# Kernel optimization log

Hardware: AMD Instinct MI355X
Metric: run time of the kernel (lower is better)

## Reference

```python
"""One inference step of a 2-layer interleaved hybrid decoder: HGRN2 (layer 0) / chunked gMLP (layer 1).

Each layer is a single widened mixer sub-layer with DeepNorm post-LayerNorm:
    x <- LayerNorm(ALPHA * x + mixer(x)),  ALPHA = (2*DEPTH)**0.25.
Layer i uses mixer (i mod 2): 0 -> HGRN2 gated linear recurrence with state expansion,
1 -> chunked (128-position) causal spatial-gating MLP.

Inputs:
  x_prompt   (BATCH, SEQ, D_MODEL)           new sequences, positions 0..SEQ-1
  x_sample   (DEC_BATCH, DEC_SEQ, D_MODEL)   new tokens at positions PAST_LEN..PAST_LEN+DEC_SEQ-1
  state_hgrn (N_A_LAYERS, DEC_BATCH, N_HEADS_A, HEAD_K, HEAD_V)  recurrent HGRN2 state after PAST_LEN tokens
  weights (see setup_inputs)
Outputs (tuple):
  y_prompt          (BATCH, SEQ, D_MODEL)
  y_sample          (DEC_BATCH, DEC_SEQ, D_MODEL)
  new_hgrn_prompt   (N_A_LAYERS, BATCH, N_HEADS_A, HEAD_K, HEAD_V)      final HGRN2 state of the prompts
  new_hgrn_sample   (N_A_LAYERS, DEC_BATCH, N_HEADS_A, HEAD_K, HEAD_V)  updated HGRN2 state of the samples
  new_chunk_v_sample(N_B_LAYERS, DEC_BATCH, DEC_SEQ, E_B)             normalised v rows opening a new 128-chunk
"""
import jax, jax.numpy as jnp
from jax import lax

D_MODEL = 1024
BATCH = 8
SEQ = 2048
DEPTH = 2
DEC_BATCH = 128
DEC_SEQ = 4

EXPAND = 2
E_A = EXPAND * D_MODEL
HEAD_K = 128
N_HEADS_A = E_A // HEAD_K
HEAD_V = E_A // N_HEADS_A
CHUNK_A = 64
E_B = EXPAND * D_MODEL
CHUNK_B = 128
GROUP_B = 128
N_GROUPS_B = E_B // GROUP_B
N_A_LAYERS = (DEPTH + 1) // 2
N_B_LAYERS = DEPTH // 2
ALPHA = (2 * DEPTH) ** 0.25
BETA = (8 * DEPTH) ** -0.25
LN_EPS = 1e-5


def layer_norm(x, g, b):
    xf = x.astype(jnp.float32)
    mu = jnp.mean(xf, axis=-1, keepdims=True)
    var = jnp.mean(jnp.square(xf - mu), axis=-1, keepdims=True)
    y = (xf - mu) * lax.rsqrt(var + LN_EPS) * g.astype(jnp.float32) + b.astype(jnp.float32)
    return y.astype(x.dtype)


def hgrn2_recurrence(q, log_f, v, s0):
    """S_t = diag(f_t) S_{t-1} + (1 - f_t) v_t^T ; o_t = S_t^T q_t, evaluated chunkwise (exact per token).
    q, log_f: (B, L, H, K); v: (B, L, H, V); s0: (B, H, K, V). Returns o (B, L, H, V), S_L (B, H, K, V)."""
    bsz, seq_len, n_heads, _ = q.shape
    pad = (-seq_len) % CHUNK_A
    n_chunks = (seq_len + pad) // CHUNK_A

    def to_chunks(t):
        t = jnp.pad(t.astype(jnp.float32), ((0, 0), (0, pad), (0, 0), (0, 0)))
        return t.reshape(bsz, n_chunks, CHUNK_A, n_heads, t.shape[-1]).transpose(1, 0, 3, 2, 4)

    qc, lfc, vc = to_chunks(q), to_chunks(log_f), to_chunks(v)
    causal = jnp.tril(jnp.ones((CHUNK_A, CHUNK_A), dtype=bool))

    def step(s, inp):
        qn, lfn, vn = inp
        kn = -jnp.expm1(lfn)
        cum = jnp.cumsum(lfn, axis=2)
        cum_last = cum[:, :, -1:, :]
        q_dec = qn * jnp.exp(cum)
        k_inv = kn * jnp.exp(-cum)
        scores = jnp.where(causal, jnp.einsum('bhtk,bhsk->bhts', q_dec, k_inv), 0.0)
        o = jnp.einsum('bhts,bhsv->bhtv', scores, vn) + jnp.einsum('bhtk,bhkv->bhtv', q_dec, s)
        k_end = kn * jnp.exp(cum_last - cum)
        s_new = jnp.exp(cum_last[:, :, 0, :])[..., None] * s + jnp.einsum('bhsk,bhsv->bhkv', k_end, vn)
        return s_new, o

    s_final, o = lax.scan(step, s0.astype(jnp.float32), (qc, lfc, vc))
    o = o.transpose(1, 0, 3, 2, 4).reshape(bsz, n_chunks * CHUNK_A, n_heads, -1)[:, :seq_len]
    return o, s_final


def hgrn2_branch(x, s0, w_in, lb, gnorm, w_out):
    """x: (B, L, D); s0: (B, H, K, V); lb: (H*K,) forget lower bound. Returns (B, L, D), new state."""
    bsz, seq_len, _ = x.shape
    proj = x @ w_in
    q, f_logit, i_in, gate = jnp.split(proj, 4, axis=-1)
    q = jax.nn.silu(q).reshape(bsz, seq_len, N_HEADS_A, HEAD_K)
    log_f = jnp.logaddexp(jnp.log(lb), jnp.log1p(-lb) + jax.nn.log_sigmoid(f_logit.astype(jnp.float32)))
    log_f = log_f.reshape(bsz, seq_len, N_HEADS_A, HEAD_K)
    v = i_in.reshape(bsz, seq_len, N_HEADS_A, HEAD_V)
    o, s_new = hgrn2_recurrence(q, log_f, v, s0)
    o = o * lax.rsqrt(jnp.mean(jnp.square(o), axis=-1, keepdims=True) + LN_EPS)
    o = o * gnorm.astype(jnp.float32).reshape(N_HEADS_A, HEAD_V)
    o = o.reshape(bsz, seq_len, E_A).astype(x.dtype) * jax.nn.silu(gate)
    return o @ w_out, s_new.astype(s0.dtype)


def chunk_gmlp_branch(x, w_in, lnv_g, lnv_b, w_s, b_s, w_out):
    """Chunked causal spatial gating: u * (tril(W_s) v + b) * silu(z); chunks of CHUNK_B start at positions
    that are multiples of 128. x: (B, L, D). Returns (B, L, D) and the normalised v rows (B, L, E_B)."""
    bsz, seq_len, _ = x.shape
    proj = x @ w_in
    u, v = jnp.split(jax.nn.gelu(proj[..., :2 * E_B]), 2, axis=-1)
    z = proj[..., 2 * E_B:]
    v = layer_norm(v, lnv_g, lnv_b)
    pad = (-seq_len) % CHUNK_B
    n_chunks = (seq_len + pad) // CHUNK_B
    vc = jnp.pad(v, ((0, 0), (0, pad), (0, 0))).reshape(bsz, n_chunks, CHUNK_B, N_GROUPS_B, GROUP_B)
    w_causal = jnp.where(jnp.tril(jnp.ones((CHUNK_B, CHUNK_B), dtype=bool)), w_s, 0.0)
    mixed = jnp.einsum('gts,bnsgc->bntgc', w_causal, vc) + b_s.T[None, None, :, :, None]
    mixed = mixed.reshape(bsz, n_chunks * CHUNK_B, E_B)[:, :seq_len]
    out = u * mixed * jax.nn.silu(z)
    return out @ w_out, v


def setup_inputs(seed: int = 0) -> dict:
    key = jax.random.key(seed)
    ks = jax.random.split(key, 16)
    nrm = jax.random.normal
    f32 = jnp.float32
    return {
        "x_prompt": nrm(ks[0], (BATCH, SEQ, D_MODEL), f32),
        "x_sample": nrm(ks[1], (DEC_BATCH, DEC_SEQ, D_MODEL), f32),
        "state_hgrn": 0.5 * nrm(ks[2], (N_A_LAYERS, DEC_BATCH, N_HEADS_A, HEAD_K, HEAD_V), f32),
        "w_in_a": nrm(ks[3], (N_A_LAYERS, D_MODEL, 4 * E_A), f32) * D_MODEL ** -0.5,
        "lb_logits_a": 0.1 * nrm(ks[4], (N_A_LAYERS + 1, N_HEADS_A * HEAD_K), f32),
        "gnorm_a": 1.0 + 0.02 * nrm(ks[5], (N_A_LAYERS, E_A), f32),
        "w_out_a": nrm(ks[6], (N_A_LAYERS, E_A, D_MODEL), f32) * (E_A ** -0.5 * BETA),
        "w_in_b": nrm(ks[7], (N_B_LAYERS, D_MODEL, 3 * E_B), f32) * D_MODEL ** -0.5,
        "lnv_g_b": 1.0 + 0.02 * nrm(ks[8], (N_B_LAYERS, E_B), f32),
        "lnv_b_b": 0.02 * nrm(ks[9], (N_B_LAYERS, E_B), f32),
        "w_s_b": nrm(ks[10], (N_B_LAYERS, N_GROUPS_B, CHUNK_B, CHUNK_B), f32) * CHUNK_B ** -0.5,
        "b_s_b": 1.0 + 0.02 * nrm(ks[11], (N_B_LAYERS, N_GROUPS_B, CHUNK_B), f32),
        "w_out_b": nrm(ks[12], (N_B_LAYERS, E_B, D_MODEL), f32) * (E_B ** -0.5 * BETA),
        "ln_g": 1.0 + 0.02 * nrm(ks[13], (DEPTH, D_MODEL), f32),
        "ln_b": 0.02 * nrm(ks[14], (DEPTH, D_MODEL), f32),
    }


def reference(x_prompt, x_sample, state_hgrn, w_in_a, lb_logits_a, gnorm_a, w_out_a, w_in_b, lnv_g_b,
              lnv_b_b, w_s_b, b_s_b, w_out_b, ln_g, ln_b):
    lb_all = jnp.cumsum(jax.nn.softmax(lb_logits_a.astype(jnp.float32), axis=0), axis=0)
    hp, hs = x_prompt, x_sample
    hgrn_prompt, hgrn_sample, chunk_v_sample = [], [], []
    for layer in range(DEPTH):
        j = layer // 2
        if layer % 2 == 0:
            s_zero = jnp.zeros((hp.shape[0], N_HEADS_A, HEAD_K, HEAD_V), state_hgrn.dtype)
            dp, sp = hgrn2_branch(hp, s_zero, w_in_a[j], lb_all[j], gnorm_a[j], w_out_a[j])
            ds, ss = hgrn2_branch(hs, state_hgrn[j], w_in_a[j], lb_all[j], gnorm_a[j], w_out_a[j])
            hgrn_prompt.append(sp)
            hgrn_sample.append(ss)
        else:
            dp, _ = chunk_gmlp_branch(hp, w_in_b[j], lnv_g_b[j], lnv_b_b[j], w_s_b[j], b_s_b[j], w_out_b[j])
            ds, vs = chunk_gmlp_branch(hs, w_in_b[j], lnv_g_b[j], lnv_b_b[j], w_s_b[j], b_s_b[j], w_out_b[j])
            chunk_v_sample.append(vs)
        hp = layer_norm(ALPHA * hp + dp, ln_g[layer], ln_b[layer])
        hs = layer_norm(ALPHA * hs + ds, ln_g[layer], ln_b[layer])
    return (hp, hs, jnp.stack(hgrn_prompt), jnp.stack(hgrn_sample), jnp.stack(chunk_v_sample))
```

## Files before the change

kernel.hip:

```cpp
#include <hip/hip_runtime.h>
#include <hip/hip_cooperative_groups.h>
#include <cstdio>
#include <cstdint>
namespace cg = cooperative_groups;
#define MK_MULTI 0
namespace pg8 {
#define PG8_LAS __attribute__((address_space(3)))
typedef unsigned short bf16_t;
typedef short bf16x8 __attribute__((ext_vector_type(8)));
typedef float f32x4 __attribute__((ext_vector_type(4)));
typedef unsigned u32x4 __attribute__((ext_vector_type(4)));
constexpr int BM = 256, BK = 64, HALF = 128, HTB = HALF * BK * 2  , STAGE_BYTES = 8 * HTB, NXCD = 8, WGM = 8;

__host__ __device__ __forceinline__ int lds_byte(int r, int c) { const int st = (r >> 4) * 2 + (c >> 5), rr = r & 15, cc = c & 31, ob = rr * 64 + cc * 2; return st * 1024 + (ob ^ (((ob >> 9) & 1) << 5)); }
__host__ __device__ __forceinline__ void stage_rc(int b, int& R, int& C) { const int st = b / 1024, sb = b % 1024, swz = sb ^ (((sb >> 9) & 1) << 5); R = (st >> 1) * 16 + swz / 64; C = (st & 1) * 32 + (swz % 64) / 2; }
__host__ __device__ __forceinline__ int perm32(int rho) { const int n = rho >> 4, i = rho & 15; return 8 * (i >> 2) + 4 * n + (i & 3); }

struct Unit { int pm, pn; };
struct Gemm { const bf16_t* A; const bf16_t* Bt; int M, N, K; int nt = 0; };

struct StaticOrder {
    int nM, nN, nwg, G, c;
    __host__ __device__ void init(int M, int N, int G_, int c_) { nM = M / BM; nN = N / BM; nwg = nM * nN; G = G_; c = c_; }
    __host__ __device__ bool next(int i, Unit& u) const {
// ... 326 lines not shown
        if ((++sp & 255u) == 0u) { if (xb_ld(&bar[XB_TMO])) break; if (sp > XB_SPIN_CAP) { atomicAdd(&bar[XB_TMO], 1u); break; } }
    }
    nloc = mine > 0u ? mine : 1u; nx = cnt > 0u ? cnt : 1u;
}

__device__ __forceinline__ void xcd_barrier(const XcdBarrier& b) {
    asm volatile("s_waitcnt vmcnt(0)" ::: "memory");
    __syncthreads();
    if (threadIdx.x == 0) {
        unsigned* bar = b.bar;
        __builtin_amdgcn_s_waitcnt(0);
        unsigned nloc = b.st[0], nx = b.st[1];
        if (nloc == 0u) { xcd_barrier_complete(bar, b.x, nloc, nx); b.st[0] = nloc; b.st[1] = nx; }
        const unsigned old = xb_add(&bar[XB_XSUB(b.x)], 1u);
        const unsigned gen = old / nloc;
        if (old + 1u == (gen + 1u) * nloc) {
            __builtin_amdgcn_fence(__ATOMIC_RELEASE, "agent");
            asm volatile("s_waitcnt vmcnt(0)" ::: "memory");
            const unsigned og = xb_add(&bar[XB_TOP], 1u);
            const unsigned tg = og / nx;
            if (og + 1u == (tg + 1u) * nx) xb_add(&bar[XB_TOPGEN], 1u);
            else XB_SPIN(xb_ld(&bar[XB_TOPGEN]) == tg, bar);
            __builtin_amdgcn_fence(__ATOMIC_ACQUIRE, "agent");
            xb_add(&bar[XB_XGEN(b.x)], 1u);
            asm volatile("s_waitcnt vmcnt(0)" ::: "memory");
        } else {
            XB_SPIN(xb_ld(&bar[XB_XGEN(b.x)]) == gen, bar);
            __builtin_amdgcn_fence(__ATOMIC_ACQUIRE, "agent");
            asm volatile("s_waitcnt vmcnt(0)" ::: "memory");
        }
    }
    __syncthreads();
}

struct Ptrs {
    const float *xp, *xs, *state, *w_in_a, *lb_logits, *gnorm, *w_out_a, *w_in_b, *lnv_g, *lnv_b, *w_s, *b_s, *w_out_b, *ln_g, *ln_b;
    float* out; unsigned char* ws;
};

__device__ __forceinline__ void p0_prologue(const Ptrs& P, LAS unsigned char* lds) {
    const int tid = threadIdx.x, lane = tid & 63, wave = __builtin_amdgcn_readfirstlane(tid >> 6);
    LAS float* scr = (LAS float*)(lds + wave * 16384);
    const int gw = blockIdx.x * 8 + wave, NGW = gridDim.x * 8;
    constexpr int I_A = (DM / 64) * (4 * EA / 32), I_OA = (EA / 64) * (DM / 32), I_B = (DM / 64) * (3 * EA / 32), I_OB = I_OA, NITEMS = I_A + I_OA + I_B + I_OB;
    for (int it = gw; it < NITEMS; it += NGW) {
        int r = it;
        if (r < I_A) { p0_transpose_item(P.w_in_a, DM, 4 * EA, (bf16*)(P.ws + WS_WINA), scr, r, lane); continue; } r -= I_A;
        if (r < I_OA) { p0_transpose_item(P.w_out_a, EA, DM, (bf16*)(P.ws + WS_WOUTA), scr, r, lane); continue; } r -= I_OA;
        if (r < I_B) { p0_transpose_item(P.w_in_b, DM, 3 * EA, (bf16*)(P.ws + WS_WINB), scr, r, lane, true); continue; } r -= I_B;
        p0_transpose_item(P.w_out_b, EA, DM, (bf16*)(P.ws + WS_WOUTB), scr, r, lane);
    }
    const size_t gtid = (size_t)blockIdx.x * 512 + tid, GT = (size_t)gridDim.x * 512;
    {
        const f32x4* xp4 = (const f32x4*)P.xp; const f32x4* xs4 = (const f32x4*)P.xs; v2u* xb = (v2u*)(P.ws + WS_XB);
        constexpr size_t NP4 = (size_t)MP * DM / 4, NT4 = (size_t)MT * DM / 4;
        for (size_t q = gtid; q < NT4; q += 4 * GT) { f32x4 v[4];
#pragma unroll
            for (int k = 0; k < 4; ++k) { size_t qq = q + k * GT; qq = qq < NT4 ? qq : NT4 - 1; v[k] = __builtin_nontemporal_load(qq < NP4 ? xp4 + qq : xs4 + (qq - NP4)); }
#pragma unroll
            for (int k = 0; k < 4; ++k) { const size_t qq = q + k * GT; if (qq < NT4) { v2u o; o.x = pkbf(v[k].x, v[k].y); o.y = pkbf(v[k].z, v[k].w); xb[qq] = o; } } }
    }
    {
        const f32x4* w4 = (const f32x4*)P.w_s; v2u* wb = (v2u*)(P.ws + WS_WSB);
        for (size_t q = gtid; q < (size_t)16 * 128 * 128 / 4; q += GT) { const int e = (int)(q * 4), s = e & 127, t = (e >> 7) & 127; const f32x4 v = w4[q];
            v2u o; o.x = pkbf(s <= t ? v.x : 0.f, s + 1 <= t ? v.y : 0.f); o.y = pkbf(s + 2 <= t ? v.z : 0.f, s + 3 <= t ? v.w : 0.f); wb[q] = o; }
    }
    if (gtid < 2048) { float* lb = (float*)(P.ws + WS_LB); lb[gtid] = 1.0f / (1.0f + expf(P.lb_logits[2048 + gtid] - P.lb_logits[gtid])); }
    if (gtid < 4) { ((unsigned*)(P.ws + WS_CTL))[64 * gtid] = 0u; }
}

struct OneUnit {
    pg8::Unit u0;
    __device__ __forceinline__ bool next(int i, pg8::Unit& u) const { if (i != 0) return false; u = u0; return true; }
    __device__ __forceinline__ void a_ready(const pg8::Unit&) const {}
    __device__ __forceinline__ void done(const pg8::Unit&) const {}
};
template <bool FINAL, int NR, bool PARTS = false>
__device__ __forceinline__ void ln_rows(const Ptrs& P, const f32x4* g4, const f32x4* b4, int mbase, int mstride, int mend, int lane) {
    const bf16* D = (const bf16*)(P.ws + WS_D); bf16* H1B = (bf16*)(P.ws + WS_XB);
    f32x4 v[NR][4]; float s[NR];
#pragma unroll
    for (int k = 0; k < NR; ++k) { int m = mbase + k * mstride; m = m < mend ? m : mend - 1;
        f32x4 x[4];
        if (FINAL) { const v2u* h4 = (const v2u*)(H1B + (size_t)m * DM);
#pragma unroll
            for (int j = 0; j < 4; ++j) { const v2u r = __builtin_nontemporal_load(h4 + 64 * j + lane); x[j].x = bf_lo(r.x); x[j].y = bf_hi(r.x); x[j].z = bf_lo(r.y); x[j].w = bf_hi(r.y); } }
        else { const f32x4* x4 = (const f32x4*)(m < MP ? P.xp + (size_t)m * DM : P.xs + (size_t)(m - MP) * DM);
#pragma unroll
            for (int j = 0; j < 4; ++j) x[j] = __builtin_nontemporal_load(x4 + 64 * j + lane); }
        if (PARTS) { const f32x4* d4 = (const f32x4*)(P.ws + WS_DP) + (size_t)(m - MP) * (DM / 4);
#pragma unroll
            for (int j = 0; j < 4; ++j) v[k][j] = x[j] * ALPHA + ((d4[64 * j + lane] + d4[64 * j + lane + 512 * DM / 4]) + (d4[64 * j + lane + 2 * 512 * DM / 4] + d4[64 * j + lane + 3 * 512 * DM / 4])); }
        else { const v2u* d4 = (const v2u*)(D + (size_t)m * DM);
#pragma unroll
            for (int j = 0; j < 4; ++j) { const v2u r = __builtin_nontemporal_load(d4 + 64 * j + lane); f32x4 d; d.x = bf_lo(r.x); d.y = bf_hi(r.x); d.z = bf_lo(r.y); d.w = bf_hi(r.y); v[k][j] = x[j] * ALPHA + d; } } }
#pragma unroll
    for (int k = 0; k < NR; ++k) { s[k] = 0.f;
#pragma unroll
        for (int j = 0; j < 4; ++j) s[k] += (v[k][j].x + v[k][j].y) + (v[k][j].z + v[k][j].w); }
#pragma unroll
    for (int o = 1; o < 64; o <<= 1) {
#pragma unroll
        for (int k = 0; k < NR; ++k) s[k] += __shfl_xor(s[k], o); }
#pragma unroll
    for (int k = 0; k < NR; ++k) { const float mean = s[k] * (1.0f / DM); s[k] = 0.f;
#pragma unroll
        for (int j = 0; j < 4; ++j) { v[k][j] = v[k][j] - mean; s[k] += (v[k][j].x * v[k][j].x + v[k][j].y * v[k][j].y) + (v[k][j].z * v[k][j].z + v[k][j].w * v[k][j].w); } }
#pragma unroll
    for (int o = 1; o < 64; o <<= 1) {
#pragma unroll
        for (int k = 0; k < NR; ++k) s[k] += __shfl_xor(s[k], o); }
#pragma unroll
    for (int j = 0; j < 4; ++j) { const f32x4 gg = g4[64 * j + lane], bb = b4[64 * j + lane];
#pragma unroll
        for (int k = 0; k < NR; ++k) { const int m = mbase + k * mstride; if (m < mend) { const float rstd = __builtin_amdgcn_rsqf(s[k] * (1.0f / DM) + LN_EPS); const f32x4 y = v[k][j] * rstd * gg + bb;
            if (FINAL) { __builtin_nontemporal_store(y, (f32x4*)(P.out + OUT_Y + (size_t)m * DM) + 64 * j + lane); }
            else { v2u o; o.x = pkbf(y.x, y.y); o.y = pkbf(y.z, y.w); ((v2u*)(H1B + (size_t)m * DM))[64 * j + lane] = o; } } } }
}
template <bool FINAL>
__device__ __forceinline__ void ln_phase(const Ptrs& P, LAS unsigned char* lds, int layer) {
    const int tid = threadIdx.x, lane = tid & 63, wave = tid >> 6;
    const int G = (int)gridDim.x, bx = (int)blockIdx.x;
    const f32x4* g4 = (const f32x4*)(P.ln_g + layer * DM); const f32x4* b4 = (const f32x4*)(P.ln_b + layer * DM);
    if (G <= 32) {
        for (int m = bx * 8 + wave; m < MT; m += G * 8) ln_rows<FINAL, 1>(P, g4, b4, m, 0, MT, lane);
        return;
    }
    if (bx < 32) {
        unsigned* cnt = (unsigned*)(P.ws + WS_CTL) + 64 * (2 + layer);
        const int unit = bx >> 2, ks = bx & 3;
        pg8::Gemm g{(const bf16*)(P.ws + WS_O) + ks * 512, (const bf16*)(P.ws + (FINAL ? WS_WOUTB : WS_WOUTA)) + ks * 512, MT, DM, EA, 8};
        OneUnit S; S.u0.pm = MP / 256 + (unit >> 2); S.u0.pn = unit & 3;
        pg8::EpiF32 E{(float*)(P.ws + WS_DP) + (size_t)ks * 512 * DM - (size_t)MP * DM, DM};
        pg8::gemm_phase<pg8::EpiF32, OneUnit, true, true>(lds, g, S, E);
        asm volatile("s_waitcnt vmcnt(0)" ::: "memory");
        __syncthreads();
        if (tid == 0) {
            __builtin_amdgcn_fence(__ATOMIC_RELEASE, "agent"); asm volatile("s_waitcnt vmcnt(0)" ::: "memory");
            __hip_atomic_fetch_add(cnt, 1u, __ATOMIC_RELAXED, __HIP_MEMORY_SCOPE_AGENT);
            while (__hip_atomic_load(cnt, __ATOMIC_RELAXED, __HIP_MEMORY_SCOPE_AGENT) < 32u) __builtin_amdgcn_s_sleep(4);
            __builtin_amdgcn_fence(__ATOMIC_ACQUIRE, "agent"); asm volatile("s_waitcnt vmcnt(0)" ::: "memory");
        }
        __syncthreads();
        __builtin_amdgcn_fence(__ATOMIC_ACQUIRE, "agent");
        ln_rows<FINAL, 2, true>(P, g4, b4, MP + bx * 16 + wave * 2, 1, MT, lane);
    } else {
        const int nw = (G - 32) * 8;
        for (int m = (bx - 32) * 8 + wave; m < MP; m += 3 * nw) ln_rows<FINAL, 3>(P, g4, b4, m, nw, MP, lane);
    }
}

#define MFMA16(a, b, c) __builtin_amdgcn_mfma_f32_16x16x32_bf16((a), (b), (c), 0, 0, 0)
__device__ __forceinline__ void hgrn_unit(LAS unsigned char* lds, const bf16* Q, const bf16* LF, const bf16* V, const bf16* G, bf16* O, const float* gnorm,
                                          int m0, int h, float* s_out) {
    const int tid = threadIdx.x, lane = tid & 63, wid = __builtin_amdgcn_readfirstlane(tid >> 6);
    const int i = lane & 15, g = lane >> 4, wq = wid & 3, hc = h * 128;
    constexpr int SQ = 136, SK = 72, nch = 32;
    LAS unsigned char* QD = lds; LAS unsigned char* KI = lds + 17408; LAS unsigned char* KET = lds + 34816; LAS unsigned char* VT = lds + 53248; LAS unsigned char* ST = lds + 71680;
    LAS float* DEC = (LAS float*)(lds + 106496); LAS float* GN = (LAS float*)(lds + 111104);
    if (tid < 128) GN[tid] = gnorm[hc + tid];
    if (wid < 4) {
        const int t0 = 16 * wid;
        v2u gq_n[8], gq_c[8], po[8];
        const bf16* gp = G + ((size_t)h * MT + (size_t)(m0 + t0 + i)) * 128 + 4 * g;
        bf16* orow = O + (size_t)(m0 + t0 + i) * 2048 + hc + 4 * g;
        bf16* prow = orow;
#define LOAD_GATE(nn) do { const int nc_ = (nn) < nch ? (nn) : nch - 1; const bf16* gb_ = gp + (size_t)nc_ * 8192; \
        _Pragma("unroll") for (int vt = 0; vt < 8; ++vt) gq_n[vt] = __builtin_nontemporal_load((const v2u*)(gb_ + 16 * vt)); } while (0)
#define STORE_PREV() do { _Pragma("unroll") for (int vt = 0; vt < 8; ++vt) *(v2u*)(prow + 16 * vt) = po[vt]; } while (0)
        LOAD_GATE(0);
        const size_t pfo = ((size_t)h * MT + (size_t)(m0 + t0 + (lane >> 4))) * 128 + 8 * (lane & 15);
        const bf16* pfq = Q + pfo; const bf16* pfl = LF + pfo; const bf16* pfv = V + pfo;
        v4u pf[12]; unsigned pfx = 0u;
#pragma unroll
        for (int j = 0; j < 12; ++j) pf[j] = (v4u){0u, 0u, 0u, 0u};
        for (int n = 0; n < nch; ++n) {
            int i_ = i, g_ = g; asm volatile("" : "+v"(i_), "+v"(g_));
#pragma unroll
            for (int vt = 0; vt < 8; ++vt) gq_c[vt] = gq_n[vt];
#pragma unroll
            for (int j = 0; j < 12; ++j) pfx ^= (pf[j].x ^ pf[j].y) ^ (pf[j].z ^ pf[j].w);
            { const int nc_ = (n + 2) < nch ? (n + 2) : nch - 1; const size_t co_ = (size_t)nc_ * 8192;
#pragma unroll
              for (int j = 0; j < 4; ++j) { pf[j] = *(const v4u*)(pfq + co_ + (size_t)j * 4 * 128); pf[4 + j] = *(const v4u*)(pfl + co_ + (size_t)j * 4 * 128); pf[8 + j] = *(const v4u*)(pfv + co_ + (size_t)j * 4 * 128); } }
            if (n > 0) STORE_PREV();
            LOAD_GATE(n + 1);
            __syncthreads();
            {
                bf16x8 bq[4];
#pragma unroll
                for (int kk = 0; kk < 4; ++kk) bq[kk] = *(const LAS bf16x8*)(QD + ((t0 + i_) * SQ + 32 * kk + 8 * g_) * 2);
                bf16x8 pc[2];
                {
                    f32x4 sT[4];
#pragma unroll
                    for (int st = 0; st < 4; ++st) {
                        f32x4 a4 = (f32x4){0.f, 0.f, 0.f, 0.f};
#pragma unroll
                        for (int kk = 0; kk < 4; ++kk) { const bf16x8 a = *(const LAS bf16x8*)(KI + ((16 * st + i_) * SQ + 32 * kk + 8 * g_) * 2); a4 = MFMA16(a, bq[kk], a4); }
#pragma unroll
                        for (int r = 0; r < 4; ++r) if (16 * st + 4 * g_ + r > t0 + i_) a4[r] = 0.f;
                        sT[st] = a4;
                    }
#pragma unroll
                    for (int c = 0; c < 2; ++c) { v4u w; w.x = pkbf(sT[2 * c][0], sT[2 * c][1]); w.y = pkbf(sT[2 * c][2], sT[2 * c][3]); w.z = pkbf(sT[2 * c + 1][0], sT[2 * c + 1][1]); w.w = pkbf(sT[2 * c + 1][2], sT[2 * c + 1][3]);
                        pc[c] = __builtin_bit_cast(bf16x8, w); }
                }
                f32x4 oa[8]; float ss = 0.f;
#pragma unroll
                for (int vt = 0; vt < 8; ++vt) {
                    f32x4 acc = (f32x4){0.f, 0.f, 0.f, 0.f};
#pragma unroll
                    for (int c = 0; c < 2; ++c) {
                        const v2u lo = *(const LAS v2u*)(VT + ((16 * vt + i_) * SK + 32 * c + 4 * g_) * 2), hi = *(const LAS v2u*)(VT + ((16 * vt + i_) * SK + 32 * c + 16 + 4 * g_) * 2);
                        v4u w; w.x = lo.x; w.y = lo.y; w.z = hi.x; w.w = hi.y; acc = MFMA16(__builtin_bit_cast(bf16x8, w), pc[c], acc); }
#pragma unroll
                    for (int kk = 0; kk < 4; ++kk) { const bf16x8 a = *(const LAS bf16x8*)(ST + ((16 * vt + i_) * SQ + 32 * kk + 8 * g_) * 2); acc = MFMA16(a, bq[kk], acc); }
                    oa[vt] = acc; ss += (acc[0] * acc[0] + acc[1] * acc[1]) + (acc[2] * acc[2] + acc[3] * acc[3]);
                }
                ss += __shfl_xor(ss, 16); ss += __shfl_xor(ss, 32);
                const float sc = __builtin_amdgcn_rsqf(ss * (1.0f / 128.0f) + LN_EPS);
#pragma unroll
                for (int vt = 0; vt < 8; ++vt) { const v2u gg = gq_c[vt]; const f32x4 gn = *(const LAS f32x4*)(GN + 16 * vt + 4 * g_) * sc;
                    po[vt].x = pkbf(oa[vt][0] * gn[0] * bf_lo(gg.x), oa[vt][1] * gn[1] * bf_hi(gg.x)); po[vt].y = pkbf(oa[vt][2] * gn[2] * bf_lo(gg.y), oa[vt][3] * gn[3] * bf_hi(gg.y)); }
                prow = orow + (size_t)n * (64 * 2048);
            }
            __syncthreads();
        }
        STORE_PREV();
        if (pfx == 0x9e3779b9u && lane == 77) *(unsigned*)(O) = pfx;
#undef STORE_PREV
#undef LOAD_GATE
    } else {
        const int cp = i, rg = g, c0 = 32 * wq + 2 * cp;
        const size_t pofs = ((size_t)h * MT + (size_t)(m0 + 16 * rg)) * 128 + c0;
        const bf16* qp = Q + pofs; const bf16* lp = LF + pofs; const bf16* vp = V + pofs;
        unsigned rq[16], rl[16], rv[16];
        unsigned sq[16], sk[16], ske0[8], ske1[8]; float det0, det1;
#define LOAD_RAW(nn) do { const int nc_ = (nn) < nch ? (nn) : nch - 1; const bf16* qb_ = qp + (size_t)nc_ * 8192; const bf16* lb_ = lp + (size_t)nc_ * 8192; const bf16* vb_ = vp + (size_t)nc_ * 8192; \
        _Pragma("unroll") for (int r = 0; r < 16; ++r) { rl[r] = *(const unsigned*)(lb_ + r * 128); rq[r] = *(const unsigned*)(qb_ + r * 128); } (void)vb_; } while (0)
#define LOAD_V(nn) do { const int nc_ = (nn) < nch ? (nn) : nch - 1; const bf16* vb_ = vp + (size_t)nc_ * 8192; _Pragma("unroll") for (int r = 0; r < 16; ++r) rv[r] = *(const unsigned*)(vb_ + r * 128); } while (0)
#define PREP_REGS() do { \
        float su0 = 0.f, su1 = 0.f; \
        _Pragma("unroll") for (int r = 0; r < 16; ++r) { const f16x2 hh = __builtin_bit_cast(f16x2, rl[r]); su0 += (float)hh.x; su1 += (float)hh.y; } \
        float off0 = 0.f, off1 = 0.f, tot0 = 0.f, tot1 = 0.f; \
        _Pragma("unroll") for (int j = 0; j < 4; ++j) { const float a_ = __shfl(su0, cpx + 16 * j), b_ = __shfl(su1, cpx + 16 * j); if (j < rgx) { off0 += a_; off1 += b_; } tot0 += a_; tot1 += b_; } \
        const float et0 = __expf(tot0), et1 = __expf(tot1); float p0 = __expf(off0), p1 = __expf(off1); det0 = et0; det1 = et1; \
        float kp0 = 0.f, kp1 = 0.f; \
        _Pragma("unroll") for (int r = 0; r < 16; ++r) { const f16x2 hh = __builtin_bit_cast(f16x2, rl[r]); const float f0 = __expf((float)hh.x), f1 = __expf((float)hh.y); \
            p0 *= f0; p1 *= f1; \
            const float ki0 = (1.0f - f0) * __builtin_amdgcn_rcpf(p0), ki1 = (1.0f - f1) * __builtin_amdgcn_rcpf(p1); const float ke0 = ki0 * et0, ke1 = ki1 * et1; \
            sq[r] = pkbf(bf_lo(rq[r]) * p0, bf_hi(rq[r]) * p1); sk[r] = pkbf(ki0, ki1); \
            if (r & 1) { ske0[r >> 1] = pkbf(kp0, ke0); ske1[r >> 1] = pkbf(kp1, ke1); } \
            kp0 = ke0; kp1 = ke1; } } while (0)
#define DUMP_REGS() do { \
        _Pragma("unroll") for (int r = 0; r < 16; ++r) { *(LAS unsigned*)(QD + ((16 * rgx + r) * SQ + c0x) * 2) = sq[r]; *(LAS unsigned*)(KI + ((16 * rgx + r) * SQ + c0x) * 2) = sk[r]; } \
        { v4u w_; w_.x = ske0[0]; w_.y = ske0[1]; w_.z = ske0[2]; w_.w = ske0[3]; *(LAS v4u*)(KET + (c0x * SK + 16 * rgx) * 2) = w_; w_.x = ske0[4]; w_.y = ske0[5]; w_.z = ske0[6]; w_.w = ske0[7]; *(LAS v4u*)(KET + (c0x * SK + 16 * rgx + 8) * 2) = w_; \
          w_.x = ske1[0]; w_.y = ske1[1]; w_.z = ske1[2]; w_.w = ske1[3]; *(LAS v4u*)(KET + ((c0x + 1) * SK + 16 * rgx) * 2) = w_; w_.x = ske1[4]; w_.y = ske1[5]; w_.z = ske1[6]; w_.w = ske1[7]; *(LAS v4u*)(KET + ((c0x + 1) * SK + 16 * rgx + 8) * 2) = w_; \
          _Pragma("unroll") for (int hh_ = 0; hh_ < 2; ++hh_) { \
            w_.x = (rv[8 * hh_ + 0] & 0xffffu) | (rv[8 * hh_ + 1] << 16); w_.y = (rv[8 * hh_ + 2] & 0xffffu) | (rv[8 * hh_ + 3] << 16); w_.z = (rv[8 * hh_ + 4] & 0xffffu) | (rv[8 * hh_ + 5] << 16); w_.w = (rv[8 * hh_ + 6] & 0xffffu) | (rv[8 * hh_ + 7] << 16); \
            *(LAS v4u*)(VT + (c0x * SK + 16 * rgx + 8 * hh_) * 2) = w_; \
            w_.x = (rv[8 * hh_ + 0] >> 16) | (rv[8 * hh_ + 1] & 0xffff0000u); w_.y = (rv[8 * hh_ + 2] >> 16) | (rv[8 * hh_ + 3] & 0xffff0000u); w_.z = (rv[8 * hh_ + 4] >> 16) | (rv[8 * hh_ + 5] & 0xffff0000u); w_.w = (rv[8 * hh_ + 6] >> 16) | (rv[8 * hh_ + 7] & 0xffff0000u); \
            *(LAS v4u*)(VT + ((c0x + 1) * SK + 16 * rgx + 8 * hh_) * 2) = w_; } } \
        if (rgx == 0) { f32x2 p_; p_.x = det0; p_.y = det1; *(LAS f32x2*)(DEC + c0x) = p_; } } while (0)
        f32x4 S[8][2];
#define WRITE_ST() do { _Pragma("unroll") for (int kt = 0; kt < 8; ++kt) _Pragma("unroll") for (int j = 0; j < 2; ++j) { v2u w_; w_.x = pkbf(S[kt][j][0], S[kt][j][1]); w_.y = pkbf(S[kt][j][2], S[kt][j][3]); \
        *(LAS v2u*)(ST + ((16 * (2 * wq + j) + i) * SQ + 16 * kt + 4 * g) * 2) = w_; } } while (0)
#pragma unroll
        for (int kt = 0; kt < 8; ++kt)
#pragma unroll
            for (int j = 0; j < 2; ++j) S[kt][j] = (f32x4){0.f, 0.f, 0.f, 0.f};
        LOAD_RAW(0); LOAD_V(0);
        WRITE_ST();
        { const int cpx = cp, rgx = rg, c0x = c0; PREP_REGS(); (void)c0x; }
        LOAD_RAW(1);
        for (int n = 0; n < nch; ++n) {
            int i_ = i, g_ = g; asm volatile("" : "+v"(i_), "+v"(g_));
            const int cpx = i_, rgx = g_, c0x = 32 * wq + 2 * i_;
            DUMP_REGS();
            asm volatile("" ::: "memory");
            LOAD_V(n + 1);
            __syncthreads();
            {
                bf16x8 bv[2][2];
#pragma unroll
                for (int j = 0; j < 2; ++j)
#pragma unroll
                    for (int c = 0; c < 2; ++c) bv[j][c] = *(const LAS bf16x8*)(VT + ((16 * (2 * wq + j) + i_) * SK + 32 * c + 8 * g_) * 2);
#pragma unroll
                for (int kt = 0; kt < 8; ++kt) {
                    const f32x4 d = *(const LAS f32x4*)(DEC + 16 * kt + 4 * g_);
                    const bf16x8 a0 = *(const LAS bf16x8*)(KET + ((16 * kt + i_) * SK + 8 * g_) * 2), a1 = *(const LAS bf16x8*)(KET + ((16 * kt + i_) * SK + 32 + 8 * g_) * 2);
#pragma unroll
                    for (int j = 0; j < 2; ++j) { f32x4 acc = S[kt][j] * d; acc = MFMA16(a0, bv[j][0], acc); acc = MFMA16(a1, bv[j][1], acc); S[kt][j] = acc; }
                }
            }
            PREP_REGS();
            LOAD_RAW(n + 2);
            __syncthreads();
            WRITE_ST();
        }
        {
            float* op = s_out + (4 * g) * 128 + 32 * wq + i;
#pragma unroll
            for (int kt = 0; kt < 8; ++kt) {
#pragma unroll
                for (int j = 0; j < 2; ++j)
#pragma unroll
                    for (int r = 0; r < 4; ++r) __builtin_nontemporal_store(S[kt][j][r], op + r * 128 + 16 * j);
                op += 2048; asm volatile("" : "+v"(op));
            }
        }
#undef WRITE_ST
#undef DUMP_REGS
#undef PREP_REGS
#undef LOAD_RAW
#undef LOAD_V
    }
}

__device__ __forceinline__ void hgrn_sample_units(LAS unsigned char* lds, const bf16* Q, const bf16* LF, const bf16* V, const bf16* G, bf16* O, const float* gnorm,
                                                  const float* state, float* out_hs, int su0, int stride) {
    const int tid = threadIdx.x, lane = tid & 63, wid = tid >> 6, kr = tid >> 5, vc = tid & 31;
    LAS float* SQv = (LAS float*)lds; LAS float* SFv = SQv + 512; LAS float* SKv = SQv + 1024; LAS float* SVv = SQv + 1536; LAS float* RED = SQv + 2048;
    if (su0 >= 2048) return;
    f32x4 S[8], Sn[8]; unsigned short nq, nl, nv;
    const int tt = tid >> 7, tk = tid & 127;
#define SU_LOAD(su_) do { const int b_ = (su_) >> 4, h_ = (su_) & 15; const f32x4* sp_ = (const f32x4*)(state + (size_t)(su_) * 16384 + kr * 128 + 4 * vc); \
        _Pragma("unroll") for (int p = 0; p < 8; ++p) Sn[p] = __builtin_nontemporal_load(sp_ + p * 512); \
        const size_t idx_ = ((size_t)h_ * MT + (size_t)(MP + 4 * b_ + tt)) * 128 + tk; nq = Q[idx_]; nl = LF[idx_]; nv = V[idx_]; } while (0)
    SU_LOAD(su0);
    for (int su = su0; su < 2048; su += stride) {
        const int b = su >> 4, h = su & 15;
#pragma unroll
        for (int p = 0; p < 8; ++p) S[p] = Sn[p];
        { const float q = __builtin_bit_cast(float, (unsigned)nq << 16), v = __builtin_bit_cast(float, (unsigned)nv << 16);
          const float f = __expf((float)__builtin_bit_cast(_Float16, nl));
          SQv[tid] = q; SFv[tid] = f; SKv[tid] = 1.0f - f; SVv[tid] = v; }
        { const int sn = (su + stride) < 2048 ? (su + stride) : su; SU_LOAD(sn); }
        __syncthreads();
        f32x4 o[4];
#pragma unroll
        for (int t = 0; t < 4; ++t) {
            const f32x4 vv = *(const LAS f32x4*)(SVv + t * 128 + 4 * vc); f32x4 acc = (f32x4){0.f, 0.f, 0.f, 0.f};
#pragma unroll
            for (int p = 0; p < 8; ++p) { const int k = t * 128 + kr + 16 * p; const float f = SFv[k], kn = SKv[k], q = SQv[k]; S[p] = S[p] * f + vv * kn; acc += S[p] * q; }
            o[t] = acc;
        }
        { f32x4* op = (f32x4*)(out_hs + (size_t)su * 16384 + kr * 128 + 4 * vc);
#pragma unroll
          for (int p = 0; p < 8; ++p) __builtin_nontemporal_store(S[p], op + p * 512); }
#pragma unroll
        for (int t = 0; t < 4; ++t) { o[t].x += __shfl_xor(o[t].x, 32); o[t].y += __shfl_xor(o[t].y, 32); o[t].z += __shfl_xor(o[t].z, 32); o[t].w += __shfl_xor(o[t].w, 32); }
        if (lane < 32) {
#pragma unroll
            for (int t = 0; t < 4; ++t) *(LAS f32x4*)(RED + (wid * 4 + t) * 128 + 4 * vc) = o[t];
        }
        __syncthreads();
        if (wid < 4) {
            const int t = wid; float a0 = 0.f, a1 = 0.f;
#pragma unroll
            for (int w2 = 0; w2 < 8; ++w2) { a0 += RED[(w2 * 4 + t) * 128 + lane]; a1 += RED[(w2 * 4 + t) * 128 + lane + 64]; }
            const float ss = wave_sum(a0 * a0 + a1 * a1); const float sc = __builtin_amdgcn_rsqf(ss * (1.0f / 128.0f) + LN_EPS);
            const int row = MP + 4 * b + t; const size_t gi = ((size_t)h * MT + (size_t)row) * 128;
            const float g0 = __builtin_bit_cast(float, (unsigned)G[gi + lane] << 16), g1 = __builtin_bit_cast(float, (unsigned)G[gi + lane + 64] << 16);
            bf16* orow = O + (size_t)row * 2048 + h * 128;
            orow[lane] = (bf16)(pkbf(a0 * sc * gnorm[h * 128 + lane] * g0, 0.f) & 0xffffu); orow[lane + 64] = (bf16)(pkbf(a1 * sc * gnorm[h * 128 + lane + 64] * g1, 0.f) & 0xffffu);
        }
        __syncthreads();
    }
#undef SU_LOAD
}

__device__ __forceinline__ void hgrn_phase(const Ptrs& P, LAS unsigned char* lds, int ctr_idx) {
    const bf16* Q = (const bf16*)(P.ws + WS_Q); const bf16* LF = (const bf16*)(P.ws + WS_LF); const bf16* V = (const bf16*)(P.ws + WS_V); const bf16* G = (const bf16*)(P.ws + WS_G);
    bf16* O = (bf16*)(P.ws + WS_O);
    const int Gd = (int)gridDim.x, bx = (int)blockIdx.x;
    const bool split = Gd > 128;
    if (!split || bx < 128) {
        for (int pu = bx; pu < 128; pu += (split ? 128 : Gd)) {
#ifdef PROBE_P2MODE
            if (ctr_idx == 1 && PROBE_P2MODE == 2) break;
#endif
            hgrn_unit(lds, Q, LF, V, G, O, P.gnorm, (pu >> 4) * 2048, pu & 15, P.out + OUT_HP + (size_t)pu * 16384); }
    }
    if (!split || bx >= 128) {
        const int sid = split ? bx - 128 : bx, ns = split ? Gd - 128 : Gd;
        if (split) {
            if (sid < 64 && Gd >= 192) {
                pg8::Gemm g{(const bf16*)(P.ws + WS_XB), (const bf16*)(P.ws + WS_WINA), MT, 4 * EA, DM};
                OneUnit S; S.u0.pm = MP / 256 + (sid >> 5); S.u0.pn = sid & 31;
                pg8::EpiHgrnIn E{(bf16*)(P.ws + WS_Q), (const float*)(P.ws + WS_LB)};
                pg8::gemm_phase<pg8::EpiHgrnIn, OneUnit, true, true>(lds, g, S, E);
            }
            unsigned* cnt = (unsigned*)(P.ws + WS_CTL) + 64;
            asm volatile("s_waitcnt vmcnt(0)" ::: "memory");
            __syncthreads();
            if (threadIdx.x == 0) {
                __builtin_amdgcn_fence(__ATOMIC_RELEASE, "agent"); asm volatile("s_waitcnt vmcnt(0)" ::: "memory");
                __hip_atomic_fetch_add(cnt, 1u, __ATOMIC_RELAXED, __HIP_MEMORY_SCOPE_AGENT);
                while (__hip_atomic_load(cnt, __ATOMIC_RELAXED, __HIP_MEMORY_SCOPE_AGENT) < (unsigned)ns) __builtin_amdgcn_s_sleep(4);
                __builtin_amdgcn_fence(__ATOMIC_ACQUIRE, "agent"); asm volatile("s_waitcnt vmcnt(0)" ::: "memory");
            }
            __syncthreads();
            __builtin_amdgcn_fence(__ATOMIC_ACQUIRE, "agent");
        }
        hgrn_sample_units(lds, Q, LF, V, G, O, P.gnorm, P.state, P.out + OUT_HS, sid, ns);
    }
    (void)ctr_idx;
}

__device__ __forceinline__ void gate_phase(const Ptrs& P, LAS unsigned char* lds) {
    const int tid = threadIdx.x, lane = tid & 63, wid = __builtin_amdgcn_readfirstlane(tid >> 6);
    const int i = lane & 15, g = lane >> 4;
    constexpr int SW = 136;
    const bf16* U = (const bf16*)(P.ws + WS_U); const bf16* Vb = (const bf16*)(P.ws + WS_VB); bf16* GT = (bf16*)(P.ws + WS_O);
    const float* part = (const float*)(P.ws + WS_PART); const bf16* WSB = (const bf16*)(P.ws + WS_WSB);
    LAS unsigned char* WT = lds; LAS unsigned char* VNT = lds + 34816; LAS f32x2* STT = (LAS f32x2*)(lds + 69632);
    int cur_grp = -1;
    for (int u = blockIdx.x; u < 2048; u += gridDim.x) {
        const int grp = u & 15, m0 = (u >> 4) * 128;
        v2u uq[8]; float bq_[8];
        { const size_t og0 = ((size_t)grp * MT + (size_t)(m0 + i)) * 128 + 16 * wid + 4 * g;
#pragma unroll
          for (int tt = 0; tt < 8; ++tt) { uq[tt] = __builtin_nontemporal_load((const v2u*)(U + og0 + (size_t)tt * 16 * 128)); bq_[tt] = P.b_s[grp * 128 + 16 * tt + i]; } }
        __syncthreads();
        if (grp != cur_grp) {
#pragma unroll
            for (int it = 0; it < 4; ++it) { const int idx = tid + 512 * it, row = idx >> 4, c16 = idx & 15;
                *(LAS v4u*)(WT + (row * SW) * 2 + c16 * 16) = *(const v4u*)(WSB + (size_t)grp * 16384 + row * 128 + c16 * 8); }
            cur_grp = grp;
        }
        unsigned vraw[16];
#pragma unroll
        for (int r = 0; r < 16; ++r) vraw[r] = __builtin_nontemporal_load((const unsigned*)(Vb + ((size_t)grp * MT + (size_t)(m0 + 16 * wid + r)) * 128 + 2 * lane));
        if (tid < 128) { const f32x2* pr = (const f32x2*)(part + (size_t)(m0 + tid) * 64); float s = 0.f, ss = 0.f;
#pragma unroll
            for (int j = 0; j < 32; ++j) { const f32x2 p = pr[j]; s += p.x; ss += p.y; }
            const float mean = s * (1.0f / 2048.0f), var = ss * (1.0f / 2048.0f) - mean * mean; f32x2 o; o.x = mean; o.y = 1.0f / sqrtf(var + LN_EPS); STT[tid] = o; }
        __syncthreads();
        {
            const int c0 = grp * 128 + 2 * lane; const float g0 = P.lnv_g[c0], g1 = P.lnv_g[c0 + 1], b0 = P.lnv_b[c0], b1 = P.lnv_b[c0 + 1];
            float y0[16], y1[16];
#pragma unroll
            for (int r = 0; r < 16; ++r) { const int row = 16 * wid + r; const unsigned raw = vraw[r]; const f32x2 st = STT[row];
                y0[r] = (bf_lo(raw) - st.x) * st.y * g0 + b0; y1[r] = (bf_hi(raw) - st.x) * st.y * g1 + b1; }
#pragma unroll
            for (int hh = 0; hh < 2; ++hh) { v4u w0, w1;
                w0.x = pkbf(y0[8 * hh + 0], y0[8 * hh + 1]); w0.y = pkbf(y0[8 * hh + 2], y0[8 * hh + 3]); w0.z = pkbf(y0[8 * hh + 4], y0[8 * hh + 5]); w0.w = pkbf(y0[8 * hh + 6], y0[8 * hh + 7]);
                w1.x = pkbf(y1[8 * hh + 0], y1[8 * hh + 1]); w1.y = pkbf(y1[8 * hh + 2], y1[8 * hh + 3]); w1.z = pkbf(y1[8 * hh + 4], y1[8 * hh + 5]); w1.w = pkbf(y1[8 * hh + 6], y1[8 * hh + 7]);
                *(LAS v4u*)(VNT + ((2 * lane) * SW + 16 * wid + 8 * hh) * 2) = w0; *(LAS v4u*)(VNT + ((2 * lane + 1) * SW + 16 * wid + 8 * hh) * 2) = w1; }
        }
        __syncthreads();
        {
            bf16x8 av[4];
#pragma unroll
            for (int kk = 0; kk < 4; ++kk) av[kk] = *(const LAS bf16x8*)(VNT + ((16 * wid + i) * SW + 32 * kk + 8 * g) * 2);
#pragma unroll
            for (int tt = 0; tt < 8; ++tt) {
                f32x4 acc = (f32x4){0.f, 0.f, 0.f, 0.f};
#pragma unroll
                for (int kk = 0; kk < 4; ++kk) if (kk <= (tt >> 1)) { const bf16x8 b = *(const LAS bf16x8*)(WT + ((16 * tt + i) * SW + 32 * kk + 8 * g) * 2); acc = MFMA16(av[kk], b, acc); }
                const int t = 16 * tt + i; const float bias = bq_[tt];
                const size_t off = (size_t)(m0 + t) * 2048 + grp * 128 + 16 * wid + 4 * g;
                const v2u uu = uq[tt];
                v2u w; w.x = pkbf(bf_lo(uu.x) * (acc[0] + bias), bf_hi(uu.x) * (acc[1] + bias));
                w.y = pkbf(bf_lo(uu.y) * (acc[2] + bias), bf_hi(uu.y) * (acc[3] + bias));
                *(v2u*)(GT + off) = w;
            }
        }
    }
    for (int sb = (int)gridDim.x - 1 - (int)blockIdx.x; sb < 128; sb += gridDim.x) {
        __syncthreads();
        const int mrow = MP + 4 * sb;
        if (tid < 4) { const f32x2* pr = (const f32x2*)(part + (size_t)(mrow + tid) * 64); float s = 0.f, ss = 0.f;
            for (int j = 0; j < 32; ++j) { const f32x2 p = pr[j]; s += p.x; ss += p.y; }
            const float mean = s * (1.0f / 2048.0f), var = ss * (1.0f / 2048.0f) - mean * mean; f32x2 o; o.x = mean; o.y = 1.0f / sqrtf(var + LN_EPS); STT[tid] = o; }
        __syncthreads();
        const int c = 4 * tid, grp = c >> 7;
        const f32x4 lg = *(const f32x4*)(P.lnv_g + c), lb = *(const f32x4*)(P.lnv_b + c);
        f32x4 vn[4];
#pragma unroll
        for (int t = 0; t < 4; ++t) { const v2u raw = *(const v2u*)(Vb + ((size_t)grp * MT + (size_t)(mrow + t)) * 128 + (c & 127)); const f32x2 st = STT[t];
            f32x4 x; x.x = bf_lo(raw.x); x.y = bf_hi(raw.x); x.z = bf_lo(raw.y); x.w = bf_hi(raw.y);
            vn[t] = (x - st.x) * st.y * lg + lb;
            __builtin_nontemporal_store(vn[t], (f32x4*)(P.out + OUT_CV + (size_t)(4 * sb + t) * 2048 + c)); }
#pragma unroll
        for (int t = 0; t < 4; ++t) { const float bias = P.b_s[grp * 128 + t]; f32x4 mx = (f32x4){bias, bias, bias, bias};
#pragma unroll
            for (int s = 0; s < 4; ++s) if (s <= t) mx += vn[s] * P.w_s[(size_t)grp * 16384 + t * 128 + s];
            const size_t off = (size_t)(mrow + t) * 2048 + c; const size_t offg = ((size_t)grp * MT + (size_t)(mrow + t)) * 128 + (c & 127); const v2u uu = *(const v2u*)(U + offg);
            v2u w; w.x = pkbf(bf_lo(uu.x) * mx.x, bf_hi(uu.x) * mx.y); w.y = pkbf(bf_lo(uu.y) * mx.z, bf_hi(uu.y) * mx.w);
            *(v2u*)(GT + off) = w; }
    }
}

struct Args { const float* in[15]; float* out; unsigned char* ws; int ph_lo, ph_hi; };
__global__ void __launch_bounds__(512, 2) mk_fwd(Args a) {
    extern __shared__ __attribute__((aligned(16))) unsigned char lds_raw[];
    LAS unsigned char* lds = (LAS unsigned char*)lds_raw;
    Ptrs P;
    P.xp = a.in[0]; P.xs = a.in[1]; P.state = a.in[2]; P.w_in_a = a.in[3]; P.lb_logits = a.in[4]; P.gnorm = a.in[5]; P.w_out_a = a.in[6]; P.w_in_b = a.in[7];
    P.lnv_g = a.in[8]; P.lnv_b = a.in[9]; P.w_s = a.in[10]; P.b_s = a.in[11]; P.w_out_b = a.in[12]; P.ln_g = a.in[13]; P.ln_b = a.in[14]; P.out = a.out; P.ws = a.ws;
    const int lo = a.ph_lo, hi = a.ph_hi;
    volatile LAS unsigned* bst = (volatile LAS unsigned*)(lds + 131072 + 64);
    if (threadIdx.x == 0) { bst[0] = 0u; bst[1] = 0u; }
    __syncthreads();
    XcdBarrier bar = xcd_barrier_post((unsigned*)(P.ws + WS_BAR), bst);
    if (lo < 0) cg::this_grid().sync();
#define IN(k) (lo <= (k) && (k) < hi)
#define SEAM(k) do { if (IN(k) && IN((k) + 1)) { xcd_barrier(bar); } } while (0)
#ifndef PROBE_REP
#define PROBE_REP -1
#endif
#define REP(k) for (int rep_ = 0; rep_ < ((PROBE_REP == (k)) ? 2 : 1); ++rep_, (void)((PROBE_REP == (k) && rep_ == 1) ? (cg::this_grid().sync(), 0) : 0))
    const int G = (int)gridDim.x, c = (int)blockIdx.x;
    if (IN(0)) REP(0) { p0_prologue(P, lds); }
    SEAM(0);
    if (IN(1)) REP(1) {
        const int M1 = G >= 192 ? MP : MT;
        pg8::Gemm g{(const bf16*)(P.ws + WS_XB), (const bf16*)(P.ws + WS_WINA), M1, 4 * EA, DM}; pg8::StaticOrder S; S.init(M1, 4 * EA, G, c);
        pg8::EpiHgrnIn E{(bf16*)(P.ws + WS_Q), (const float*)(P.ws + WS_LB)};
        pg8::gemm_phase<pg8::EpiHgrnIn, pg8::StaticOrder, true, true>(lds, g, S, E);
    }
    SEAM(1);
    if (IN(2)) REP(2) { hgrn_phase(P, lds, rep_); }
    SEAM(2);
    if (IN(3)) REP(3) {
        const int Mo = G > 32 ? MP : MT;
        pg8::Gemm g{(const bf16*)(P.ws + WS_O), (const bf16*)(P.ws + WS_WOUTA), Mo, DM, EA}; pg8::StaticOrder S; S.init(Mo, DM, G, c);
        pg8::EpiBf16Plain E{(bf16*)(P.ws + WS_D), DM};
        pg8::gemm_phase<pg8::EpiBf16Plain, pg8::StaticOrder, true, true>(lds, g, S, E);
    }
    SEAM(3);
    if (IN(4)) REP(4) { ln_phase<false>(P, lds, 0); }
    SEAM(4);
    if (IN(5)) REP(5) {
        pg8::Gemm g{(const bf16*)(P.ws + WS_XB), (const bf16*)(P.ws + WS_WINB), MT, 3 * EA, DM}; pg8::StaticOrder S; S.init(MT, 3 * EA, G, c);
        pg8::EpiGmlpIn E{(bf16*)(P.ws + WS_U), (float*)(P.ws + WS_PART)};
        pg8::gemm_phase<pg8::EpiGmlpIn, pg8::StaticOrder, true, true>(lds, g, S, E);
    }
    SEAM(5);
    if (IN(6)) REP(6) { gate_phase(P, lds); }
    SEAM(6);
    if (IN(7)) REP(7) {
        const int Mo = G > 32 ? MP : MT;
        pg8::Gemm g{(const bf16*)(P.ws + WS_O), (const bf16*)(P.ws + WS_WOUTB), Mo, DM, EA}; pg8::StaticOrder S; S.init(Mo, DM, G, c);
        pg8::EpiBf16Plain E{(bf16*)(P.ws + WS_D), DM};
        pg8::gemm_phase<pg8::EpiBf16Plain, pg8::StaticOrder, true, true>(lds, g, S, E);
    }
    SEAM(7);
    if (IN(8)) REP(8) { ln_phase<true>(P, lds, 1); }
#undef IN
#undef SEAM
}

extern "C" void kernel_launch(void* const* d_in, const int* in_sizes, int n_in, void* d_out, int out_size, void* d_ws, size_t ws_size, hipStream_t stream) {
    static int grid = 0;
    if (grid == 0) {
        if (n_in != 15 || ws_size < WS_END || out_size != 54001664) { fprintf(stderr, "kernel_launch: unexpected problem (n_in %d, out %d, ws %zu)\n", n_in, out_size, ws_size); grid = -1; return; }
        int dev = 0, cus = 0, per_cu = 0;
        if (hipGetDevice(&dev) != hipSuccess || hipDeviceGetAttribute(&cus, hipDeviceAttributeMultiprocessorCount, dev) != hipSuccess) { grid = -1; return; }
        if (hipFuncSetAttribute((const void*)mk_fwd, hipFuncAttributeMaxDynamicSharedMemorySize, LDS_BYTES) != hipSuccess) { fprintf(stderr, "kernel_launch: hipFuncSetAttribute failed\n"); grid = -1; return; }
        if (hipOccupancyMaxActiveBlocksPerMultiprocessor(&per_cu, (const void*)mk_fwd, 512, LDS_BYTES) != hipSuccess || per_cu < 1) { fprintf(stderr, "kernel_launch: occupancy query gave %d\n", per_cu); (void)hipGetLastError(); per_cu = 1; }
        grid = cus * 1;
        (void)in_sizes;
    }
    if (grid < 0) return;
    Args a{};
    for (int i = 0; i < 15; ++i) a.in[i] = (const float*)d_in[i];
    a.out = (float*)d_out; a.ws = (unsigned char*)d_ws;
#if MK_MULTI
    for (int p = 0; p < NPHASE; ++p) { a.ph_lo = p; a.ph_hi = p + 1; hipLaunchKernelGGL(mk_fwd, dim3(grid), dim3(512), LDS_BYTES, stream, a); }
#else
    a.ph_lo = 0; a.ph_hi = NPHASE;
    if (hipMemsetAsync((char*)d_ws + WS_BAR, 0, XCD_BAR_WORDS * 4, stream) != hipSuccess) { fprintf(stderr, "kernel_launch: memset of the barrier words failed\n"); return; }
    void* args[] = {&a};
    hipError_t e = hipLaunchCooperativeKernel((const void*)mk_fwd, dim3(grid), dim3(512), args, LDS_BYTES, stream);
    if (e != hipSuccess) fprintf(stderr, "kernel_launch: cooperative launch failed: %s (grid %d)\n", hipGetErrorString(e), grid);
#endif
}
```

Baseline: 970.3 us.

## Split HGRN prompt recurrence output across two blocks per head and drop prefetch

After: 943.7 us. 1.03x faster.

```diff
diff --git a/kernel.hip b/kernel.hip
--- a/kernel.hip
+++ b/kernel.hip
@@ -502,7 +502,7 @@
 
 #define MFMA16(a, b, c) __builtin_amdgcn_mfma_f32_16x16x32_bf16((a), (b), (c), 0, 0, 0)
 __device__ __forceinline__ void hgrn_unit(LAS unsigned char* lds, const bf16* Q, const bf16* LF, const bf16* V, const bf16* G, bf16* O, const float* gnorm,
-                                          int m0, int h, float* s_out) {
+                                          int m0, int h, float* s_out, int nb, int ne, bool store_state) {
     const int tid = threadIdx.x, lane = tid & 63, wid = __builtin_amdgcn_readfirstlane(tid >> 6);
     const int i = lane & 15, g = lane >> 4, wq = wid & 3, hc = h * 128;
     constexpr int SQ = 136, SK = 72, nch = 32;
@@ -518,22 +518,13 @@
 #define LOAD_GATE(nn) do { const int nc_ = (nn) < nch ? (nn) : nch - 1; const bf16* gb_ = gp + (size_t)nc_ * 8192; \
         _Pragma("unroll") for (int vt = 0; vt < 8; ++vt) gq_n[vt] = __builtin_nontemporal_load((const v2u*)(gb_ + 16 * vt)); } while (0)
 #define STORE_PREV() do { _Pragma("unroll") for (int vt = 0; vt < 8; ++vt) *(v2u*)(prow + 16 * vt) = po[vt]; } while (0)
-        LOAD_GATE(0);
-        const size_t pfo = ((size_t)h * MT + (size_t)(m0 + t0 + (lane >> 4))) * 128 + 8 * (lane & 15);
-        const bf16* pfq = Q + pfo; const bf16* pfl = LF + pfo; const bf16* pfv = V + pfo;
-        v4u pf[12]; unsigned pfx = 0u;
-#pragma unroll
-        for (int j = 0; j < 12; ++j) pf[j] = (v4u){0u, 0u, 0u, 0u};
-        for (int n = 0; n < nch; ++n) {
+        LOAD_GATE(nb);
+        for (int n = 0; n < ne; ++n) {
+            if (n < nb) { __syncthreads(); __syncthreads(); continue; }
             int i_ = i, g_ = g; asm volatile("" : "+v"(i_), "+v"(g_));
 #pragma unroll
             for (int vt = 0; vt < 8; ++vt) gq_c[vt] = gq_n[vt];
-#pragma unroll
-            for (int j = 0; j < 12; ++j) pfx ^= (pf[j].x ^ pf[j].y) ^ (pf[j].z ^ pf[j].w);
-            { const int nc_ = (n + 2) < nch ? (n + 2) : nch - 1; const size_t co_ = (size_t)nc_ * 8192;
-#pragma unroll
-              for (int j = 0; j < 4; ++j) { pf[j] = *(const v4u*)(pfq + co_ + (size_t)j * 4 * 128); pf[4 + j] = *(const v4u*)(pfl + co_ + (size_t)j * 4 * 128); pf[8 + j] = *(const v4u*)(pfv + co_ + (size_t)j * 4 * 128); } }
-            if (n > 0) STORE_PREV();
+            if (n > nb) STORE_PREV();
             LOAD_GATE(n + 1);
             __syncthreads();
             {
@@ -578,7 +569,6 @@
             __syncthreads();
         }
         STORE_PREV();
-        if (pfx == 0x9e3779b9u && lane == 77) *(unsigned*)(O) = pfx;
 #undef STORE_PREV
 #undef LOAD_GATE
     } else {
@@ -624,7 +614,7 @@
         WRITE_ST();
         { const int cpx = cp, rgx = rg, c0x = c0; PREP_REGS(); (void)c0x; }
         LOAD_RAW(1);
-        for (int n = 0; n < nch; ++n) {
+        for (int n = 0; n < ne; ++n) {
             int i_ = i, g_ = g; asm volatile("" : "+v"(i_), "+v"(g_));
             const int cpx = i_, rgx = g_, c0x = 32 * wq + 2 * i_;
             DUMP_REGS();
@@ -650,7 +640,7 @@
             __syncthreads();
             WRITE_ST();
         }
-        {
+        if (store_state) {
             float* op = s_out + (4 * g) * 128 + 32 * wq + i;
 #pragma unroll
             for (int kt = 0; kt < 8; ++kt) {
@@ -671,7 +661,8 @@
 
 __device__ __forceinline__ void hgrn_sample_units(LAS unsigned char* lds, const bf16* Q, const bf16* LF, const bf16* V, const bf16* G, bf16* O, const float* gnorm,
                                                   const float* state, float* out_hs, int su0, int stride) {
-    const int tid = threadIdx.x, lane = tid & 63, wid = tid >> 6, kr = tid >> 5, vc = tid & 31;
+    int tid_ = threadIdx.x; asm volatile("" : "+v"(tid_));
+    const int tid = tid_, lane = tid & 63, wid = tid >> 6, kr = tid >> 5, vc = tid & 31;
     LAS float* SQv = (LAS float*)lds; LAS float* SFv = SQv + 512; LAS float* SKv = SQv + 1024; LAS float* SVv = SQv + 1536; LAS float* RED = SQv + 2048;
     if (su0 >= 2048) return;
     f32x4 S[8], Sn[8]; unsigned short nq, nl, nv;
@@ -726,36 +717,17 @@
     const bf16* Q = (const bf16*)(P.ws + WS_Q); const bf16* LF = (const bf16*)(P.ws + WS_LF); const bf16* V = (const bf16*)(P.ws + WS_V); const bf16* G = (const bf16*)(P.ws + WS_G);
     bf16* O = (bf16*)(P.ws + WS_O);
     const int Gd = (int)gridDim.x, bx = (int)blockIdx.x;
-    const bool split = Gd > 128;
-    if (!split || bx < 128) {
-        for (int pu = bx; pu < 128; pu += (split ? 128 : Gd)) {
-#ifdef PROBE_P2MODE
-            if (ctr_idx == 1 && PROBE_P2MODE == 2) break;
-#endif
-            hgrn_unit(lds, Q, LF, V, G, O, P.gnorm, (pu >> 4) * 2048, pu & 15, P.out + OUT_HP + (size_t)pu * 16384); }
-    }
-    if (!split || bx >= 128) {
-        const int sid = split ? bx - 128 : bx, ns = split ? Gd - 128 : Gd;
-        if (split) {
-            if (sid < 64 && Gd >= 192) {
-                pg8::Gemm g{(const bf16*)(P.ws + WS_XB), (const bf16*)(P.ws + WS_WINA), MT, 4 * EA, DM};
-                OneUnit S; S.u0.pm = MP / 256 + (sid >> 5); S.u0.pn = sid & 31;
-                pg8::EpiHgrnIn E{(bf16*)(P.ws + WS_Q), (const float*)(P.ws + WS_LB)};
-                pg8::gemm_phase<pg8::EpiHgrnIn, OneUnit, true, true>(lds, g, S, E);
-            }
-            unsigned* cnt = (unsigned*)(P.ws + WS_CTL) + 64;
-            asm volatile("s_waitcnt vmcnt(0)" ::: "memory");
-            __syncthreads();
-            if (threadIdx.x == 0) {
-                __builtin_amdgcn_fence(__ATOMIC_RELEASE, "agent"); asm volatile("s_waitcnt vmcnt(0)" ::: "memory");
-                __hip_atomic_fetch_add(cnt, 1u, __ATOMIC_RELAXED, __HIP_MEMORY_SCOPE_AGENT);
-                while (__hip_atomic_load(cnt, __ATOMIC_RELAXED, __HIP_MEMORY_SCOPE_AGENT) < (unsigned)ns) __builtin_amdgcn_s_sleep(4);
-                __builtin_amdgcn_fence(__ATOMIC_ACQUIRE, "agent"); asm volatile("s_waitcnt vmcnt(0)" ::: "memory");
-            }
-            __syncthreads();
-            __builtin_amdgcn_fence(__ATOMIC_ACQUIRE, "agent");
-        }
-        hgrn_sample_units(lds, Q, LF, V, G, O, P.gnorm, P.state, P.out + OUT_HS, sid, ns);
+    if (Gd >= 256) {
+        constexpr int SPLIT = 12;
+        if (bx < 256) { const int pu = bx & 127; const bool late = bx >= 128;
+            hgrn_unit(lds, Q, LF, V, G, O, P.gnorm, (pu >> 4) * 2048, pu & 15, P.out + OUT_HP + (size_t)pu * 16384, late ? SPLIT : 0, late ? 32 : SPLIT, late); }
+        if (bx < 128) hgrn_sample_units(lds, Q, LF, V, G, O, P.gnorm, P.state, P.out + OUT_HS, bx, 128);
+    } else {
+        const bool split = Gd > 128;
+        if (!split || bx < 128) {
+            for (int pu = bx; pu < 128; pu += (split ? 128 : Gd)) hgrn_unit(lds, Q, LF, V, G, O, P.gnorm, (pu >> 4) * 2048, pu & 15, P.out + OUT_HP + (size_t)pu * 16384, 0, 32, true);
+        }
+        if (!split || bx >= 128) { const int sid = split ? bx - 128 : bx, ns = split ? Gd - 128 : Gd; __syncthreads(); hgrn_sample_units(lds, Q, LF, V, G, O, P.gnorm, P.state, P.out + OUT_HS, sid, ns); }
     }
     (void)ctr_idx;
 }
@@ -868,8 +840,7 @@
     if (IN(0)) REP(0) { p0_prologue(P, lds); }
     SEAM(0);
     if (IN(1)) REP(1) {
-        const int M1 = G >= 192 ? MP : MT;
-        pg8::Gemm g{(const bf16*)(P.ws + WS_XB), (const bf16*)(P.ws + WS_WINA), M1, 4 * EA, DM}; pg8::StaticOrder S; S.init(M1, 4 * EA, G, c);
+        pg8::Gemm g{(const bf16*)(P.ws + WS_XB), (const bf16*)(P.ws + WS_WINA), MT, 4 * EA, DM}; pg8::StaticOrder S; S.init(MT, 4 * EA, G, c);
         pg8::EpiHgrnIn E{(bf16*)(P.ws + WS_Q), (const float*)(P.ws + WS_LB)};
         pg8::gemm_phase<pg8::EpiHgrnIn, pg8::StaticOrder, true, true>(lds, g, S, E);
     }
```
